# Kernel optimization log

Measured on AMD Instinct MI355X. Metric: run time of the kernel, lower is better.

Reference implementation:

```python
import math
import jax, jax.numpy as jnp
from jax import lax

D_MODEL = 1024
BATCH = 8
SEQ = 8192
DEPTH = 2

GRID_W = 64
CTX_LEN = 256
N_MIXERS = 2
N_RWKV = (DEPTH + N_MIXERS - 1) // N_MIXERS
N_MLA = DEPTH // N_MIXERS
NORM_EPS = 1e-6
RWKV_HEAD = 64
RWKV_HEADS = D_MODEL // RWKV_HEAD
DECAY_LORA = 64
ICLR_LORA = 64
GN_EPS = 64e-5
N_DIR = 2
MLA_HEADS = 16
QK_NOPE = 64
QK_ROPE = 32
V_HEAD = 64
Q_LORA = 384
KV_LORA = 256
MLA_GATE = MLA_HEADS * V_HEAD
MLA_IN = Q_LORA + KV_LORA + QK_ROPE + MLA_GATE
ROPE_THETA = 10000.0
Q_BLOCK = 128


def rmsnorm(x, g, eps=NORM_EPS):
    xf = x.astype(jnp.float32)
    y = xf * lax.rsqrt(jnp.mean(xf * xf, axis=-1, keepdims=True) + eps)
    return (y * g.astype(jnp.float32)).astype(x.dtype)


def centred_shift(h):
    prev = jnp.pad(h[:, :-1], ((0, 0), (1, 0), (0, 0)))
    nxt = jnp.pad(h[:, 1:], ((0, 0), (0, 1), (0, 0)))
    return 0.5 * (prev + nxt) - h


def rwkv_prepare(h, mu, w_in, w0, w1, w2, a0, a1, a2, k_k, k_a):
    B, T, D = h.shape
    xx = centred_shift(h)
    lerp = lambda j: h + xx * mu[j]
    heads = lambda t: t.reshape(t.shape[:-1] + (RWKV_HEADS, RWKV_HEAD))
    r = heads(lerp(0) @ w_in[0])
    k = heads(lerp(1) @ w_in[1])
    v = heads(lerp(2) @ w_in[2])
    gate = lerp(3) @ w_in[3]
    xw, xa = lerp(4), lerp(5)
    wpre = w0[:, None, None, :] + jnp.einsum('nbtr,nrd->nbtd', jnp.tanh(jnp.einsum('btd,ndr->nbtr', xw, w1)), w2)
    wpre = wpre.astype(jnp.float32)
    logw = heads(-jnp.exp(-jax.nn.softplus(-wpre) - 0.5))
    a = heads(jax.nn.sigmoid(a0[:, None, None, :] + jnp.einsum('nbtr,nrd->nbtd', jnp.einsum('btd,ndr->nbtr', xa, a1), a2)))
    kkf = (k * k_k.reshape(RWKV_HEADS, RWKV_HEAD)).astype(jnp.float32)
    kk = (kkf / jnp.maximum(jnp.linalg.norm(kkf, axis=-1, keepdims=True), 1e-12)).astype(h.dtype)
    k_dir = k[None] * (1.0 + (a - 1.0) * k_a.reshape(RWKV_HEADS, RWKV_HEAD))
    b = kk[None] * a
    return r, logw, k_dir, v, -kk, b, gate


def orient_shared(t):
    return jnp.stack([t, jnp.flip(t, 1)])


def orient_dir(t):
    return jnp.stack([t[0], jnp.flip(t[1], 1)])


def wkv_scan(r, logw, k, v, a, b, s0):
    tm = lambda t: jnp.moveaxis(t.astype(jnp.float32), 2, 0)

    def step(s, inp):
        r_t, lw_t, k_t, v_t, a_t, b_t = inp
        sa = jnp.einsum('dbhij,dbhj->dbhi', s, a_t)
        s = s * jnp.exp(lw_t)[..., None, :] + sa[..., None] * b_t[..., None, :] + v_t[..., None] * k_t[..., None, :]
        return s, jnp.einsum('dbhij,dbhj->dbhi', s, r_t)

    s_fin, y = lax.scan(step, s0, (tm(r), tm(logw), tm(k), tm(v), tm(a), tm(b)))
    return jnp.moveaxis(y, 0, 2), s_fin


def rwkv_run(prep, s0):
    r, logw, k_dir, v, a_vec, b, gate = prep
    return wkv_scan(orient_shared(r), orient_dir(logw), orient_dir(k_dir), orient_shared(v),
                    orient_shared(a_vec), orient_dir(b), s0)


def rwkv_readout(y, prep, r_k, lnx_g, lnx_b, w_out):
    r, logw, k_dir, v, a_vec, b, gate = prep
    B, T, D = gate.shape
    yf = y[0] + jnp.flip(y[1], 1)
    mean = jnp.mean(yf, axis=-1, keepdims=True)
    var = jnp.mean(jnp.square(yf - mean), axis=-1, keepdims=True)
    yn = ((yf - mean) * lax.rsqrt(var + GN_EPS)).reshape(B, T, D).astype(gate.dtype) * lnx_g + lnx_b
    bonus = jnp.sum(r[None] * k_dir * r_k, axis=(0, -1))[..., None] * v
    o = (yn + bonus.reshape(B, T, D)) * jax.nn.silu(gate)
    return o @ w_out


def rwkv_mixer(h_x, h_c, mu, w_in, w0, w1, w2, a0, a1, a2, k_k, k_a, r_k, lnx_g, lnx_b, w_out, need_ctx):
    B = h_x.shape[0]
    p_c = rwkv_prepare(h_c, mu, w_in, w0, w1, w2, a0, a1, a2, k_k, k_a)
    p_x = rwkv_prepare(h_x, mu, w_in, w0, w1, w2, a0, a1, a2, k_k, k_a)
    s0 = jnp.zeros((N_DIR, B, RWKV_HEADS, RWKV_HEAD, RWKV_HEAD), jnp.float32)
    y_c, s_c = rwkv_run(p_c, s0)
    y_x, _ = rwkv_run(p_x, s_c)
    d_x = rwkv_readout(y_x, p_x, r_k, lnx_g, lnx_b, w_out)
    d_c = rwkv_readout(y_c, p_c, r_k, lnx_g, lnx_b, w_out) if need_ctx else None
    return d_x, d_c


def axial_rope_angles(T, rows):
    row = jnp.broadcast_to(jnp.arange(rows)[:, None], (rows, GRID_W)).reshape(T).astype(jnp.float32)
    col = jnp.broadcast_to(jnp.arange(GRID_W)[None, :], (rows, GRID_W)).reshape(T).astype(jnp.float32)
    n_axis = QK_ROPE // 2
    inv = 1.0 / (ROPE_THETA ** (jnp.arange(0, n_axis, 2, dtype=jnp.float32) / n_axis))
    ang = jnp.concatenate([row[:, None] * inv, col[:, None] * inv], axis=-1)
    return jnp.cos(ang), jnp.sin(ang)


def apply_rope(x, cos, sin):
    half = QK_ROPE // 2
    x1, x2 = x[..., :half], x[..., half:]
    c = cos[:, None, :].astype(x.dtype)
    s = sin[:, None, :].astype(x.dtype)
    return jnp.concatenate([x1 * c - x2 * s, x1 * s + x2 * c], axis=-1)


def mla_project(h, w_in, q_norm_g, w_qb, kv_norm_g, w_kvb, cos=None, sin=None):
    B, T, D = h.shape
    p = h @ w_in
    q_c, kv_c, k_pe, gate = jnp.split(p, [Q_LORA, Q_LORA + KV_LORA, Q_LORA + KV_LORA + QK_ROPE], axis=-1)
    q = (rmsnorm(q_c, q_norm_g) @ w_qb).reshape(B, T, MLA_HEADS, QK_NOPE + QK_ROPE)
    kv = (rmsnorm(kv_c, kv_norm_g) @ w_kvb).reshape(B, T, MLA_HEADS, QK_NOPE + V_HEAD)
    q_nope, q_pe = q[..., :QK_NOPE], q[..., QK_NOPE:]
    k_nope, v = kv[..., :QK_NOPE], kv[..., QK_NOPE:]
    k_pe = k_pe[:, :, None, :]
    if cos is not None:
        q_pe = apply_rope(q_pe, cos, sin)
        k_pe = apply_rope(k_pe, cos, sin)
    q = jnp.concatenate([q_nope, q_pe], axis=-1)
    k = jnp.concatenate([k_nope, jnp.broadcast_to(k_pe, (B, T, MLA_HEADS, QK_ROPE))], axis=-1)
    return q, k, v, gate


def attend(q, k, v):
    s = jnp.einsum('bqhd,bkhd->bhqk', q, k, preferred_element_type=jnp.float32) * (1.0 / math.sqrt(QK_NOPE + QK_ROPE))
    p = jax.nn.softmax(s, axis=-1).astype(v.dtype)
    return jnp.einsum('bhqk,bkhd->bqhd', p, v, preferred_element_type=jnp.float32).astype(q.dtype)


def mla_mixer(h_x, h_c, cos, sin, w_in, q_norm_g, w_qb, kv_norm_g, w_kvb, w_out, need_ctx):
    B, T, D = h_x.shape
    L = h_c.shape[1]
    q_x, k_x, v_x, g_x = mla_project(h_x, w_in, q_norm_g, w_qb, kv_norm_g, w_kvb, cos, sin)
    q_c, k_c, v_c, g_c = mla_project(h_c, w_in, q_norm_g, w_qb, kv_norm_g, w_kvb)
    k_all = jnp.concatenate([k_x, k_c], axis=1)
    v_all = jnp.concatenate([v_x, v_c], axis=1)
    qb = q_x.reshape(B, T // Q_BLOCK, Q_BLOCK, MLA_HEADS, QK_NOPE + QK_ROPE).swapaxes(0, 1)
    o = lax.map(lambda qblk: attend(qblk, k_all, v_all), qb)
    o = o.swapaxes(0, 1).reshape(B, T, MLA_GATE)
    d_x = (o * jax.nn.silu(g_x)) @ w_out
    d_c = None
    if need_ctx:
        o_c = attend(q_c, k_c, v_c).reshape(B, L, MLA_GATE)
        d_c = (o_c * jax.nn.silu(g_c)) @ w_out
    return d_x, d_c


def setup_inputs(seed: int = 0) -> dict:
    key = jax.random.key(seed)
    ks = iter(jax.random.split(key, 40))
    nrm = lambda shape, scale: scale * jax.random.normal(next(ks), shape, jnp.float32)
    D, NR, NM = D_MODEL, N_RWKV, N_MLA
    return {
        'x': nrm((BATCH, SEQ, D), 1.0),
        'c': nrm((BATCH, D), 1.0),
        'ctx': nrm((BATCH, CTX_LEN, D), 1.0),
        'c_ctx': nrm((D,), 1.0),
        'norm_g': 1.0 + nrm((DEPTH, D), 0.05),
        'mod_w': nrm((DEPTH, D, 3 * D), 0.5 * D ** -0.5),
        'mod_b': nrm((DEPTH, 3 * D), 0.05),
        'rwkv_mu': jax.random.uniform(next(ks), (NR, 6, D), jnp.float32),
        'rwkv_w_in': nrm((NR, 4, D, D), D ** -0.5),
        'rwkv_w0': jax.random.uniform(next(ks), (NR, N_DIR, D), jnp.float32, -6.0, -1.0),
        'rwkv_w1': nrm((NR, N_DIR, D, DECAY_LORA), D ** -0.5),
        'rwkv_w2': nrm((NR, N_DIR, DECAY_LORA, D), 0.5 * DECAY_LORA ** -0.5),
        'rwkv_a0': nrm((NR, N_DIR, D), 0.1),
        'rwkv_a1': nrm((NR, N_DIR, D, ICLR_LORA), D ** -0.5),
        'rwkv_a2': nrm((NR, N_DIR, ICLR_LORA, D), 0.5 * ICLR_LORA ** -0.5),
        'rwkv_k_k': 0.85 + nrm((NR, D), 0.05),
        'rwkv_k_a': 1.0 + nrm((NR, D), 0.05),
        'rwkv_r_k': nrm((NR, RWKV_HEADS, RWKV_HEAD), 0.1),
        'rwkv_lnx_g': 1.0 + nrm((NR, D), 0.05),
        'rwkv_lnx_b': nrm((NR, D), 0.02),
        'rwkv_w_out': nrm((NR, D, D), D ** -0.5),
        'mla_w_in': nrm((NM, D, MLA_IN), D ** -0.5),
        'mla_q_norm_g': 1.0 + nrm((NM, Q_LORA), 0.05),
        'mla_w_qb': nrm((NM, Q_LORA, MLA_HEADS * (QK_NOPE + QK_ROPE)), Q_LORA ** -0.5),
        'mla_kv_norm_g': 1.0 + nrm((NM, KV_LORA), 0.05),
        'mla_w_kvb': nrm((NM, KV_LORA, MLA_HEADS * (QK_NOPE + V_HEAD)), KV_LORA ** -0.5),
        'mla_w_out': nrm((NM, MLA_GATE, D), MLA_GATE ** -0.5),
        'final_g': 1.0 + nrm((D,), 0.05),
    }


def reference(x, c, ctx, c_ctx, norm_g, mod_w, mod_b, rwkv_mu, rwkv_w_in, rwkv_w0, rwkv_w1, rwkv_w2,
              rwkv_a0, rwkv_a1, rwkv_a2, rwkv_k_k, rwkv_k_a, rwkv_r_k, rwkv_lnx_g, rwkv_lnx_b, rwkv_w_out,
              mla_w_in, mla_q_norm_g, mla_w_qb, mla_kv_norm_g, mla_w_kvb, mla_w_out, final_g):
    T = x.shape[1]
    ROWS = T // GRID_W
    cos, sin = axial_rope_angles(T, ROWS)
    for i in range(DEPTH):
        last = i == DEPTH - 1
        mod_x = jax.nn.silu(c) @ mod_w[i] + mod_b[i]
        mod_c = jax.nn.silu(c_ctx) @ mod_w[i] + mod_b[i]
        sh_x, sc_x, g_x = jnp.split(mod_x[:, None, :], 3, axis=-1)
        sh_c, sc_c, g_c = jnp.split(mod_c, 3, axis=-1)
        h_x = rmsnorm(x, norm_g[i]) * (1.0 + sc_x) + sh_x
        h_c = rmsnorm(ctx, norm_g[i]) * (1.0 + sc_c) + sh_c
        j = i // N_MIXERS
        if i % N_MIXERS == 0:
            d_x, d_c = rwkv_mixer(h_x, h_c, rwkv_mu[j], rwkv_w_in[j], rwkv_w0[j], rwkv_w1[j], rwkv_w2[j],
                                  rwkv_a0[j], rwkv_a1[j], rwkv_a2[j], rwkv_k_k[j], rwkv_k_a[j], rwkv_r_k[j],
                                  rwkv_lnx_g[j], rwkv_lnx_b[j], rwkv_w_out[j], not last)
        else:
            d_x, d_c = mla_mixer(h_x, h_c, cos, sin, mla_w_in[j], mla_q_norm_g[j], mla_w_qb[j],
                                 mla_kv_norm_g[j], mla_w_kvb[j], mla_w_out[j], not last)
        x = x + g_x * d_x
        if not last:
            ctx = ctx + g_c * d_c
    return rmsnorm(x, final_g)
```

## Files before the change

kernel.hip:

```cpp
#include <hip/hip_runtime.h>
#include <hip/hip_cooperative_groups.h>
#include <cstdio>
#include <cstdint>
namespace cg = cooperative_groups;

typedef unsigned short bf16_t;
typedef short bf16x8 __attribute__((ext_vector_type(8)));
typedef short s16x4 __attribute__((ext_vector_type(4)));
typedef float f32x16 __attribute__((ext_vector_type(16)));
typedef float f32x4 __attribute__((ext_vector_type(4)));
typedef float f32x2 __attribute__((ext_vector_type(2)));
typedef unsigned u32x4 __attribute__((ext_vector_type(4)));
typedef unsigned u32x2 __attribute__((ext_vector_type(2)));

constexpr int D = 1024, NB = 8, T = 8192, L = 256, TL = T + L, NTOK = NB * TL;
constexpr int NTHR = 512;

constexpr size_t U = (size_t)NTOK * 1024 * 2;
constexpr size_t OFF_H = 0, OFF_R = U, OFF_K = 2 * U, OFF_V = 3 * U, OFF_G = 4 * U, OFF_Y0 = 5 * U, OFF_Y1 = 6 * U;
constexpr size_t OFF_LORA = 7 * U;
constexpr size_t OFF_BONUS = OFF_LORA + (size_t)NTOK * 256 * 2;
constexpr size_t OFF_WIN0 = OFF_BONUS + (size_t)2 * NTOK * 16 * 4;
constexpr size_t OFF_WOUT0 = OFF_WIN0 + (size_t)4352 * 1024 * 2;
constexpr size_t OFF_WIN1 = OFF_WOUT0 + (size_t)1024 * 1024 * 2;
// ... 77 lines not shown
    if constexpr (AMODE == 1) {
      const f32x4 m0v = *(const f32x4*)(mu + k0 + scc), m1v = *(const f32x4*)(mu + k0 + scc + 4);
      const float mm[8] = {m0v[0], m0v[1], m0v[2], m0v[3], m1v[0], m1v[1], m1v[2], m1v[3]};
#pragma unroll
      for (int i = 0; i < 4; ++i) {
        const u32x4 hc = *(const u32x4*)&ra[i], hp = *(const u32x4*)&rp[i], hn = *(const u32x4*)&rn[i];
        const float fp = dprev[i] ? 0.5f : 0.f, fn = dnext[i] ? 0.5f : 0.f;
        u32x4 w;
#pragma unroll
        for (int q = 0; q < 4; ++q) {
          const float c0 = lo16(hc[q]), c1 = hi16(hc[q]);
          const float x0 = fp * lo16(hp[q]) + fn * lo16(hn[q]) - c0, x1 = fp * hi16(hp[q]) + fn * hi16(hn[q]) - c1;
          w[q] = cvtpk(c0 + x0 * mm[2 * q], c1 + x1 * mm[2 * q + 1]);
        }
        *(u32x4*)(base + (srow + 64 * i) * G_LDT + scc * 2) = w;
      }
    } else {
#pragma unroll
      for (int i = 0; i < 4; ++i) {
        *(bf16x8*)(base + (srow + 64 * i) * G_LDT + scc * 2) = ra[i];
        if constexpr (AMODE == 2) {
          const u32x4 hc = *(const u32x4*)&ra[i];
#pragma unroll
          for (int q = 0; q < 4; ++q) { const float c0 = lo16(hc[q]), c1 = hi16(hc[q]); ssq[i] += c0 * c0 + c1 * c1; }
        }
      }
    }
#pragma unroll
    for (int i = 0; i < NBR; ++i) *(bf16x8*)(base + 256 * G_LDT + (srow + 64 * i) * G_LDT + scc * 2) = rb[i];
  };
  const int nk = K >> 6;
  gload(0);
  lstore(0, 0);
  __syncthreads();
#pragma unroll 1
  for (int kt = 0; kt < nk; ++kt) {
    const int s = kt & 1;
    if (kt + 1 < nk) gload((kt + 1) * 64);
    {
      const char* Ab = lds + s * G_STAGE + (wm * (32 * MI) + r32) * G_LDT + hi * 16;
      const char* Bb = lds + s * G_STAGE + 256 * G_LDT + (wn * 64 + r32) * G_LDT + hi * 16;
#pragma unroll 2
      for (int ks = 0; ks < 4; ++ks) {
        const bf16x8 b0 = *(const bf16x8*)(Bb + ks * 32), b1 = *(const bf16x8*)(Bb + 32 * G_LDT + ks * 32);
#pragma unroll
        for (int mi = 0; mi < MI; ++mi) {
          const bf16x8 a0 = *(const bf16x8*)(Ab + mi * 32 * G_LDT + ks * 32);
          acc[mi][0] = MFMA(b0, a0, acc[mi][0]); acc[mi][1] = MFMA(b1, a0, acc[mi][1]);
        }
      }
    }
    if (kt + 1 < nk) lstore(s ^ 1, (kt + 1) * 64);
    __syncthreads();
  }
  float* ssq_l = (float*)(lds + G_SSQ_OFF);
  if constexpr (AMODE == 2) {
#pragma unroll
    for (int i = 0; i < 4; ++i) { const float v = red8(ssq[i]); if ((tid & 7) == 0) ssq_l[srow + 64 * i] = v; }
    __syncthreads();
  }
#pragma unroll
  for (int mi = 0; mi < MI; ++mi) {
    const int lrow = wm * (32 * MI) + mi * 32 + r32;
    float aux = 0.f;
    if constexpr (AMODE == 2) aux = ssq_l[lrow];
#pragma unroll
    for (int ni = 0; ni < 2; ++ni) epi(lrow, wn * 64 + ni * 32 + 4 * hi, acc[mi][ni], aux);
  }
}

struct EpiBf16 {
  bf16_t* dst; int ldd; int col0; int m0; int act; float invK;
  __device__ __forceinline__ void operator()(int lrow, int nc, const f32x16& a, float aux) const {
    float sc = 1.f;
    if (invK > 0.f) sc = rsqrtf(aux * invK + 1e-6f);
    bf16_t* p = dst + (size_t)(m0 + lrow) * ldd + col0 + nc;
#pragma unroll
    for (int g = 0; g < 4; ++g) {
      float v0 = a[4 * g] * sc, v1 = a[4 * g + 1] * sc, v2 = a[4 * g + 2] * sc, v3 = a[4 * g + 3] * sc;
      if (act) {
        v0 = 1.f - 2.f / (__expf(2.f * v0) + 1.f); v1 = 1.f - 2.f / (__expf(2.f * v1) + 1.f);
        v2 = 1.f - 2.f / (__expf(2.f * v2) + 1.f); v3 = 1.f - 2.f / (__expf(2.f * v3) + 1.f);
      }
      st_bf16x4(p + 8 * g, v0, v1, v2, v3);
    }
  }
};
struct EpiResid {
  const float* xin; float* xout; const float* gvec; int n0;
  __device__ __forceinline__ void operator()(int lrow, int nc, const f32x16& a, float) const {
    const size_t o = (size_t)lrow * 1024 + n0 + nc;
#pragma unroll
    for (int g = 0; g < 4; ++g) {
      const f32x4 xv = *(const f32x4*)(xin + o + 8 * g), gv = *(const f32x4*)(gvec + n0 + nc + 8 * g);
      f32x4 r; r[0] = xv[0] + gv[0] * a[4 * g]; r[1] = xv[1] + gv[1] * a[4 * g + 1]; r[2] = xv[2] + gv[2] * a[4 * g + 2]; r[3] = xv[3] + gv[3] * a[4 * g + 3];
      *(f32x4*)(xout + o + 8 * g) = r;
    }
  }
};
struct EpiMlaIn {
  bf16_t *QC, *KVC, *KPE, *G1; const float* rope; int n0; int m0;
  __device__ __forceinline__ void operator()(int lrow, int nc, const f32x16& a, float) const {
    const int row = m0 + lrow, gc = n0 + nc, g32 = gc & ~31;
    if (g32 == 640) {
      const int t = (m0 % TL) + lrow, hi4 = gc - 640;
      bf16_t* p = KPE + (size_t)row * 32;
      if (t < T) {
        const f32x2* tr = (const f32x2*)rope + (t >> 6) * 8 + hi4;
        const f32x2* tc = (const f32x2*)rope + (t & 63) * 8 + hi4;
        float o1[8], o2[8];
#pragma unroll
        for (int e = 0; e < 4; ++e) {
          const f32x2 cs0 = tr[e], cs1 = tc[e];
          const float x1a = a[e], x2a = a[8 + e];
          const float x1b = a[4 + e], x2b = a[12 + e];
          o1[e] = x1a * cs0[0] - x2a * cs0[1]; o2[e] = x1a * cs0[1] + x2a * cs0[0];
          o1[4 + e] = x1b * cs1[0] - x2b * cs1[1]; o2[4 + e] = x1b * cs1[1] + x2b * cs1[0];
        }
        st_bf16x4(p + hi4, o1[0], o1[1], o1[2], o1[3]);
        st_bf16x4(p + 8 + hi4, o1[4], o1[5], o1[6], o1[7]);
        st_bf16x4(p + 16 + hi4, o2[0], o2[1], o2[2], o2[3]);
        st_bf16x4(p + 24 + hi4, o2[4], o2[5], o2[6], o2[7]);
      } else {
#pragma unroll
        for (int g = 0; g < 4; ++g) st_bf16x4(p + 8 * g + hi4, a[4 * g], a[4 * g + 1], a[4 * g + 2], a[4 * g + 3]);
      }
      return;
    }
    if (g32 > 640 && g32 < 768) return;
    bf16_t* p;
    if (gc < 384) p = QC + (size_t)row * 384 + gc;
    else if (gc < 640) p = KVC + (size_t)row * 256 + (gc - 384);
    else p = G1 + (size_t)row * 1024 + (gc - 768);
#pragma unroll
    for (int g = 0; g < 4; ++g) st_bf16x4(p + 8 * g, a[4 * g], a[4 * g + 1], a[4 * g + 2], a[4 * g + 3]);
// ... 62 lines not shown
    for (int i = tid; i < 9 * 1024; i += NTHR) {
      const int bi = i >> 10, k = i & 1023;
      const float cv = bi < 8 ? p.in[1][bi * 1024 + k] : p.in[3][k];
      sil[i] = cv / (1.f + __expf(-cv));
    }
    __syncthreads();
    float* mod = (float*)(ws + OFF_MOD);
    for (int item = blockIdx.x; item < 192; item += gridDim.x) {
      const int l = item / 96, n0 = (item % 96) * 32, col = tid & 31, kg = tid >> 5;
      float acc[9];
#pragma unroll
      for (int bi = 0; bi < 9; ++bi) acc[bi] = 0.f;
      const float* wp = p.in[5] + ((size_t)l * 1024 + kg * 64) * 3072 + n0 + col;
      for (int kk = 0; kk < 64; ++kk) {
        const float w = wp[(size_t)kk * 3072];
#pragma unroll
        for (int bi = 0; bi < 9; ++bi) acc[bi] += sil[bi * 1024 + kg * 64 + kk] * w;
      }
#pragma unroll
      for (int bi = 0; bi < 9; ++bi) red[(kg * 9 + bi) * 32 + col] = acc[bi];
      __syncthreads();
      if (tid < 288) {
        const int bi = tid >> 5;
        float s = 0.f;
#pragma unroll
        for (int g = 0; g < 16; ++g) s += red[(g * 9 + bi) * 32 + col];
        mod[((size_t)l * 9 + bi) * 3072 + n0 + col] = s + p.in[6][l * 3072 + n0 + col];
      }
      __syncthreads();
    }
  }
}

__device__ void phase_norm(const float* xsrc, const float* csrc, const float* ng, const float* mod, bf16_t* H) {
  const int lane = threadIdx.x & 63, gw = blockIdx.x * 8 + (threadIdx.x >> 6), nw = gridDim.x * 8;
  for (int n = gw; n < NTOK; n += nw) {
    const int b = n / TL, t = n - b * TL;
    const float* src; int bi;
    if (t < T) { src = xsrc + ((size_t)b * T + t) * D; bi = b; } else { src = csrc + ((size_t)b * L + (t - T)) * D; bi = 8; }
    f32x4 v[4]; float ss = 0.f;
#pragma unroll
    for (int i = 0; i < 4; ++i) { v[i] = *(const f32x4*)(src + i * 256 + lane * 4); ss += v[i][0] * v[i][0] + v[i][1] * v[i][1] + v[i][2] * v[i][2] + v[i][3] * v[i][3]; }
    ss = wave_sum(ss);
    const float rstd = rsqrtf(ss * (1.f / 1024.f) + 1e-6f);
    const float* m = mod + bi * 3072;
#pragma unroll
    for (int i = 0; i < 4; ++i) {
      const int c = i * 256 + lane * 4;
      const f32x4 g4 = *(const f32x4*)(ng + c), sh = *(const f32x4*)(m + c), sc = *(const f32x4*)(m + 1024 + c);
      float o[4];
#pragma unroll
      for (int e = 0; e < 4; ++e) o[e] = v[i][e] * rstd * g4[e] * (1.f + sc[e]) + sh[e];
      st_bf16x4(H + (size_t)n * 1024 + c, o[0], o[1], o[2], o[3]);
    }
  }
}

constexpr int LERP3_SPLIT = 63488;
__device__ __forceinline__ bf16_t* lerp_base(const Params& p, int j, int row) {
  if (j == 0) return (bf16_t*)(p.ws + OFF_Y0);
  if (j == 1) return (bf16_t*)(p.ws + OFF_Y1);
  if (j == 2) return (bf16_t*)p.out;
  if (row < LERP3_SPLIT) return (bf16_t*)p.out + (size_t)NTOK * 1024;
  return (bf16_t*)(p.ws + WS_END) - (size_t)LERP3_SPLIT * 1024;
}
__device__ __forceinline__ void norm_row(const Params& p, const float* mod, int n, int lane, float (&h)[16]) {
  const int b = n / TL, t = n - b * TL;
  const float* src; int bi;
  if (t < T) { src = p.in[0] + ((size_t)b * T + t) * D; bi = b; } else { src = p.in[2] + ((size_t)b * L + (t - T)) * D; bi = 8; }
  f32x4 v[4]; float ss = 0.f;
#pragma unroll
  for (int i = 0; i < 4; ++i) { v[i] = *(const f32x4*)(src + i * 256 + lane * 4); ss += v[i][0] * v[i][0] + v[i][1] * v[i][1] + v[i][2] * v[i][2] + v[i][3] * v[i][3]; }
  ss = wave_sum(ss);
  const float rstd = rsqrtf(ss * (1.f / 1024.f) + 1e-6f);
  const float* m = mod + bi * 3072;
#pragma unroll
  for (int i = 0; i < 4; ++i) {
    const int c = i * 256 + lane * 4;
    const f32x4 g4 = *(const f32x4*)(p.in[4] + c), sh = *(const f32x4*)(m + c), sc = *(const f32x4*)(m + 1024 + c);
#pragma unroll
    for (int e = 0; e < 4; ++e) {
      const float hv = v[i][e] * rstd * g4[e] * (1.f + sc[e]) + sh[e];
      h[4 * i + e] = __uint_as_float(cvtpk(hv, 0.f) << 16);
    }
  }
}
__device__ void phase_norm_lerp(const Params& p, const float* mod) {
  const int lane = threadIdx.x & 63, gw = blockIdx.x * 8 + (threadIdx.x >> 6), nw = gridDim.x * 8;
  const int per = (NTOK + nw - 1) / nw;
  const int r0 = gw * per, r1 = (r0 + per < NTOK) ? r0 + per : NTOK;
  if (r0 >= r1) return;
  bf16_t* H = (bf16_t*)(p.ws + OFF_H);
  float mu[4][16];
#pragma unroll
  for (int j = 0; j < 4; ++j)
#pragma unroll
    for (int i = 0; i < 4; ++i) {
      const f32x4 m4 = *(const f32x4*)(p.in[7] + j * 1024 + i * 256 + lane * 4);
      mu[j][4 * i] = m4[0]; mu[j][4 * i + 1] = m4[1]; mu[j][4 * i + 2] = m4[2]; mu[j][4 * i + 3] = m4[3];
    }
  float hp[16], hc[16], hn[16];
  if (r0 > 0) norm_row(p, mod, r0 - 1, lane, hp);
  else {
#pragma unroll
    for (int e = 0; e < 16; ++e) hp[e] = 0.f;
  }
  norm_row(p, mod, r0, lane, hc);
  for (int n = r0; n < r1; ++n) {
    const int t = n % TL;
    if (n + 1 < NTOK) norm_row(p, mod, n + 1, lane, hn);
    else {
#pragma unroll
      for (int e = 0; e < 16; ++e) hn[e] = 0.f;
    }
    const float fp = (t != 0 && t != T) ? 0.5f : 0.f, fn = (t != T - 1 && t != TL - 1) ? 0.5f : 0.f;
#pragma unroll
    for (int i = 0; i < 4; ++i) st_bf16x4(H + (size_t)n * 1024 + i * 256 + lane * 4, hc[4 * i], hc[4 * i + 1], hc[4 * i + 2], hc[4 * i + 3]);
#pragma unroll
    for (int j = 0; j < 4; ++j) {
      bf16_t* dst = lerp_base(p, j, n) + (size_t)n * 1024 + lane * 4;
#pragma unroll
      for (int i = 0; i < 4; ++i) {
        float o[4];
#pragma unroll
        for (int e = 0; e < 4; ++e) { const float c = hc[4 * i + e]; o[e] = c + (fp * hp[4 * i + e] + fn * hn[4 * i + e] - c) * mu[j][4 * i + e]; }
        st_bf16x4(dst + i * 256, o[0], o[1], o[2], o[3]);
      }
    }
#pragma unroll
    for (int e = 0; e < 16; ++e) { hp[e] = hc[e]; hc[e] = hn[e]; }
  }
}

__device__ void phase_final(float* out, const float* fg) {
  const int lane = threadIdx.x & 63, gw = blockIdx.x * 8 + (threadIdx.x >> 6), nw = gridDim.x * 8;
  for (int n = gw; n < NB * T; n += nw) {
    float* src = out + (size_t)n * D;
    f32x4 v[4]; float ss = 0.f;
#pragma unroll
    for (int i = 0; i < 4; ++i) { v[i] = *(const f32x4*)(src + i * 256 + lane * 4); ss += v[i][0] * v[i][0] + v[i][1] * v[i][1] + v[i][2] * v[i][2] + v[i][3] * v[i][3]; }
    ss = wave_sum(ss);
    const float rstd = rsqrtf(ss * (1.f / 1024.f) + 1e-6f);
#pragma unroll
    for (int i = 0; i < 4; ++i) {
      const int c = i * 256 + lane * 4;
      const f32x4 g4 = *(const f32x4*)(fg + c);
      f32x4 o;
#pragma unroll
      for (int e = 0; e < 4; ++e) o[e] = v[i][e] * rstd * g4[e];
      *(f32x4*)(src + c) = o;
    }
  }
}

__device__ __forceinline__ int scan_row(int g, int d, int b) {
  if (g < L) { const int tt = d ? (L - 1 - g) : g; return b * TL + T + tt; }
  g -= L; const int tt = d ? (T - 1 - g) : g; return b * TL + tt;
}
constexpr int SC_WD = 0, SC_AR = 8192, SC_BK = SC_AR + 33 * 256, SC_VV = SC_BK + 32768, SC_BUF = SC_VV + 8192;
constexpr int SC_IC = 2 * SC_BUF, SC_YB = SC_IC + 8192, SC_DUMP = SC_YB + 2 * 33 * 256, SC_END = SC_DUMP + 256;
#define MFMA16(a, b, c) __builtin_amdgcn_mfma_f32_16x16x32_bf16((a), (b), (c), 0, 0, 0)
struct ScCoef { u32x4 a0, a1; f32x4 w0, w1, w2, w3; u32x4 k0, k1, k2, k3; float vi; };
__device__ __forceinline__ ScCoef sc_ld(const char* buf, int t, int arOff, int wOff, int bkOff, int vOff) {
  ScCoef c;
  const char* ar = buf + SC_AR + t * 256 + arOff;
  c.a0 = *(const u32x4*)(ar); c.a1 = *(const u32x4*)(ar + 64);
  const char* wd = buf + SC_WD + t * 256 + wOff;
  c.w0 = *(const f32x4*)(wd); c.w1 = *(const f32x4*)(wd + 64); c.w2 = *(const f32x4*)(wd + 128); c.w3 = *(const f32x4*)(wd + 192);
  const char* bk = buf + SC_BK + t * 1024 + bkOff;
  c.k0 = *(const u32x4*)(bk); c.k1 = *(const u32x4*)(bk + 256); c.k2 = *(const u32x4*)(bk + 512); c.k3 = *(const u32x4*)(bk + 768);
  c.vi = *(const float*)(buf + SC_VV + t * 256 + vOff);
  return c;
}
__device__ void phase_scan(const Params& p, char* lds) {
  unsigned char* ws = p.ws;
  const int tid = threadIdx.x, lane = tid & 63, wid = __builtin_amdgcn_readfirstlane(tid >> 6), r32 = lane & 31, hi = lane >> 5;
  const bf16_t* Rg = (const bf16_t*)(ws + OFF_R); const bf16_t* Kg = (const bf16_t*)(ws + OFF_K); const bf16_t* Vg = (const bf16_t*)(ws + OFF_V);
  const bf16_t* Lg = (const bf16_t*)(ws + OFF_LORA);
  constexpr int NCH = TL / 32;
  for (int sidx = blockIdx.x; sidx < 256; sidx += gridDim.x) {
    const int d = sidx >> 7, b = (sidx >> 4) & 7, h = sidx & 15;
    bf16_t* Yg = (bf16_t*)(ws + (d ? OFF_Y1 : OFF_Y0));
    if (wid < 4) {
      const int cw = wid, c16 = lane & 15, q = lane >> 4;
// ... 322 lines not shown
    _Pragma("unroll") for (int dd = 0; dd < 2; ++dd) _Pragma("unroll") for (int r = 0; r < 16; ++r) o[dd][r] *= al_l[crow(r, hi)]; } } while (0)
    f32x16 pA0, pA1, pB0, pB1; float mnA, mnB, alA, alB; bf16x8 pa0, pa1, pa2, pa3;
    constexpr int NT = TL / 64;
    SLOAD(0, 0); asm volatile("s_waitcnt vmcnt(0)" ::: "memory"); SWRITE(0, 0); __syncthreads();
    at_qkt(pA0, pA1, K_lds, qr, r32, hi); at_partialSM(pA0, pA1, m_reg, mnA, alA);
    SLOAD(1, 64); SLOAD(0, 128);
    SWAIT(); SWRITE(1, 1); __syncthreads();
    for (int j = 1; j + 1 < NT; j += 2) {
      SBAR(); at_qkt(pB0, pB1, K_lds + AT_SHMK, qr, r32, hi);
      at_finishSM(pA0, pA1, alA, l_reg, pa0, pa1, pa2, pa3); SBAR();
      SLOAD(1, (j + 2) * 64); SBAR();
      pv_d0(o, vb0, pa0, pa1, pa2, pa3); at_partialSM(pB0, pB1, m_reg, mnB, alB);
      __syncthreads(); SWAIT(); SWRITE(0, 0);
      RESC(alB); __syncthreads();
      SBAR(); at_qkt(pA0, pA1, K_lds, qr, r32, hi);
      at_finishSM(pB0, pB1, alB, l_reg, pa0, pa1, pa2, pa3); SBAR();
      if (j + 3 < NT) SLOAD(0, (j + 3) * 64); SBAR();
      pv_d0(o, vb0 + AT_SHMV, pa0, pa1, pa2, pa3); at_partialSM(pA0, pA1, m_reg, mnA, alA);
      __syncthreads(); SWAIT(); SWRITE(1, 1);
      RESC(alA); __syncthreads();
    }
    SBAR(); at_qkt(pB0, pB1, K_lds + AT_SHMK, qr, r32, hi);
    at_finishSM(pA0, pA1, alA, l_reg, pa0, pa1, pa2, pa3); SBAR();
    pv_d0(o, vb0, pa0, pa1, pa2, pa3); at_partialSM(pB0, pB1, m_reg, mnB, alB);
    __syncthreads(); RESC(alB);
    at_finishSM(pB0, pB1, alB, l_reg, pa0, pa1, pa2, pa3); SBAR();
    pv_d0(o, vb0 + AT_SHMV, pa0, pa1, pa2, pa3);
    if (hi == 0) li_l[r32] = l_reg;
    asm volatile("s_waitcnt lgkmcnt(0)" ::: "memory");
    float rli[16];
#pragma unroll
    for (int r = 0; r < 16; ++r) rli[r] = __builtin_amdgcn_rcpf(li_l[crow(r, hi)]);
    bf16_t* Gw = G1 + (row0 + qblk * 256 + wid * 32) * 1024 + h * 64 + r32;
#pragma unroll
    for (int r = 0; r < 16; ++r) {
      const int orow = crow(r, hi);
#pragma unroll
      for (int d0 = 0; d0 < 2; ++d0) {
        bf16_t* gp = Gw + (size_t)orow * 1024 + d0 * 32;
        const float gt = bf2f(*gp);
        *gp = f2bf(o[d0][r] * rli[r] * gt * sigmoidf_(gt));
      }
    }
    __syncthreads();
#undef SLOAD
#undef SWRITE
#undef SWAIT
#undef RESC
  }
}

__global__ __launch_bounds__(NTHR, 1) void fwd_megakernel(Params p) {
  extern __shared__ __attribute__((aligned(16))) char lds[];
  cg::grid_group grid = cg::this_grid();
  unsigned char* ws = p.ws;
  bf16_t* H = (bf16_t*)(ws + OFF_H);
  float* mod = (float*)(ws + OFF_MOD);
  float* CTX1 = (float*)(ws + OFF_CTX1);

  phase_prologue(p, lds);
  grid.sync();
  phase_norm_lerp(p, mod);
  grid.sync();
  {
    const bf16_t* WIN0 = (const bf16_t*)(ws + OFF_WIN0);
    const int nbig = 264 * 16;
    for (int tile = blockIdx.x; tile < nbig + 264 * 2; tile += gridDim.x) {
      EpiBf16 e; e.invK = 0.f;
      if (tile < nbig) {
        const int mt = tile >> 4, jn = tile & 15, j = jn >> 2, n4 = jn & 3, m0 = mt * 256;
        e.dst = (bf16_t*)(ws + OFF_R + (size_t)j * U); e.ldd = 1024; e.col0 = n4 * 256; e.act = 0; e.m0 = m0;
        gemm_tile<0, 256>(lerp_base(p, j, m0), 1024, WIN0 + (size_t)(j * 1024 + n4 * 256) * 1024, 1024, m0, nullptr, lds, e);
      } else {
        const int t2 = tile - nbig, mt = t2 >> 1, nt = 32 + (t2 & 1), m0 = mt * 256;
        e.dst = (bf16_t*)(ws + OFF_LORA); e.ldd = 256; e.col0 = (nt - 32) * 128; e.act = (nt == 32) ? 1 : 0; e.m0 = m0;
        gemm_tile<1, 128>(H, 1024, WIN0 + (size_t)nt * 128 * 1024, 1024, m0, p.in[7] + (nt - 28) * 1024, lds, e);
      }
    }
  }
  grid.sync();
  phase_scan(p, lds);
  grid.sync();
  phase_readout(p);
  grid.sync();
  {
    const bf16_t* A = (const bf16_t*)(ws + OFF_G); const bf16_t* W = (const bf16_t*)(ws + OFF_WOUT0);
    for (int tile = blockIdx.x; tile < 264 * 4; tile += gridDim.x) {
      const int mt = tile >> 2, nt = tile & 3, m0 = mt * 256;
      const int b = m0 / TL, t0 = m0 - b * TL;
      EpiResid e;
      if (t0 < T) { const size_t orow = (size_t)b * T + t0; e.xin = p.in[0] + orow * 1024; e.xout = p.out + orow * 1024; e.gvec = mod + (size_t)b * 3072 + 2048; }
      else { const size_t orow = (size_t)b * L + (t0 - T); e.xin = p.in[2] + orow * 1024; e.xout = CTX1 + orow * 1024; e.gvec = mod + (size_t)8 * 3072 + 2048; }
      e.n0 = nt * 256;
      gemm_tile<0, 256>(A, 1024, W + (size_t)nt * 256 * 1024, 1024, m0, nullptr, lds, e);
    }
  }
  grid.sync();
  phase_norm(p.out, CTX1, p.in[4] + 1024, mod + 9 * 3072, H);
  grid.sync();
  {
    const bf16_t* W = (const bf16_t*)(ws + OFF_WIN1);
    for (int tile = blockIdx.x; tile < 264 * 7; tile += gridDim.x) {
      const int mt = tile / 7, nt = tile % 7, m0 = mt * 256;
      EpiMlaIn e; e.QC = (bf16_t*)(ws + OFF_QC); e.KVC = (bf16_t*)(ws + OFF_KVC); e.KPE = (bf16_t*)(ws + OFF_KPE); e.G1 = (bf16_t*)(ws + OFF_G1);
      e.rope = (const float*)(ws + OFF_ROPE); e.n0 = nt * 256; e.m0 = m0;
      gemm_tile<0, 256>(H, 1024, W + (size_t)nt * 256 * 1024, 1024, m0, nullptr, lds, e);
    }
  }
  grid.sync();
  {
    const bf16_t* WQ = (const bf16_t*)(ws + OFF_WQB); const bf16_t* WKV = (const bf16_t*)(ws + OFF_WKVB);
    const int nq = 256 * 6, nkv = 264 * 8;
    for (int tile = blockIdx.x; tile < nq + nkv; tile += gridDim.x) {
      EpiBf16 e; e.act = 0;
      if (tile < nq) {
        const int mt2 = tile / 6, nt = tile % 6, b = mt2 >> 5, m0 = b * TL + (mt2 & 31) * 256;
        e.dst = (bf16_t*)(ws + OFF_Q); e.ldd = 1536; e.col0 = nt * 256; e.m0 = m0; e.invK = 1.f / 384.f;
        gemm_tile<2, 256>((const bf16_t*)(ws + OFF_QC), 384, WQ + (size_t)nt * 256 * 384, 384, m0, nullptr, lds, e);
      } else {
        const int t2 = tile - nq, mt = t2 >> 3, nt = t2 & 7, m0 = mt * 256;
        e.dst = (bf16_t*)(ws + OFF_KV); e.ldd = 2048; e.col0 = nt * 256; e.m0 = m0; e.invK = 1.f / 256.f;
        gemm_tile<2, 256>((const bf16_t*)(ws + OFF_KVC), 256, WKV + (size_t)nt * 256 * 256, 256, m0, nullptr, lds, e);
      }
    }
  }
  grid.sync();
  phase_attn(p, lds);
  grid.sync();
  {
    const bf16_t* A = (const bf16_t*)(ws + OFF_G1); const bf16_t* W = (const bf16_t*)(ws + OFF_WOUT1);
    for (int tile = blockIdx.x; tile < 256 * 4; tile += gridDim.x) {
      const int mt2 = tile >> 2, nt = tile & 3, b = mt2 >> 5, t0 = (mt2 & 31) * 256, m0 = b * TL + t0;
      const size_t orow = (size_t)b * T + t0;
      EpiResid e; e.xin = p.out + orow * 1024; e.xout = p.out + orow * 1024; e.gvec = mod + (size_t)(9 + b) * 3072 + 2048; e.n0 = nt * 256;
      gemm_tile<0, 256>(A, 1024, W + (size_t)nt * 256 * 1024, 1024, m0, nullptr, lds, e);
    }
  }
  grid.sync();
  phase_final(p.out, p.in[27]);
}

extern "C" void kernel_launch(void* const* d_in, const int* in_sizes, int n_in, void* d_out, int out_size, void* d_ws, size_t ws_size, hipStream_t stream) {
  static int grid_blocks = 0;
  if (grid_blocks == 0) {
    if (n_in != 28 || ws_size < WS_END + (size_t)(NTOK - LERP3_SPLIT) * 2048 || out_size != NB * T * D) { fprintf(stderr, "kernel_launch: unexpected shapes (n_in %d, ws %zu need %zu, out %d)\n", n_in, ws_size, (size_t)WS_END, out_size); grid_blocks = -1; return; }
    int dev = 0, cus = 0, per_cu = 0;
    hipGetDevice(&dev);
    hipDeviceGetAttribute(&cus, hipDeviceAttributeMultiprocessorCount, dev);
    if (hipFuncSetAttribute((const void*)fwd_megakernel, hipFuncAttributeMaxDynamicSharedMemorySize, LDS_BYTES) != hipSuccess) { fprintf(stderr, "kernel_launch: hipFuncSetAttribute failed\n"); grid_blocks = -1; return; }
    hipOccupancyMaxActiveBlocksPerMultiprocessor(&per_cu, (const void*)fwd_megakernel, NTHR, LDS_BYTES);
    if (per_cu < 1) { fprintf(stderr, "kernel_launch: occupancy query says %d blocks per CU\n", per_cu); per_cu = 1; }
    (void)hipGetLastError();
    grid_blocks = cus;
    if (grid_blocks > 256) grid_blocks = 256;
    grid_blocks &= ~7;
  }
  if (grid_blocks <= 0) return;
  Params p{};
  for (int i = 0; i < 28; ++i) p.in[i] = (const float*)d_in[i];
  p.out = (float*)d_out; p.ws = (unsigned char*)d_ws;
  void* args[] = {&p};
  hipError_t e = hipLaunchCooperativeKernel((const void*)fwd_megakernel, dim3(grid_blocks), dim3(NTHR), args, LDS_BYTES, stream);
  if (e != hipSuccess) fprintf(stderr, "cooperative launch failed: %s (grid %d)\n", hipGetErrorString(e), grid_blocks);
}
```

Baseline: 8.624 ms.

## Deepen GEMM prefetch, software-pipeline norm rows, and walk tiles per XCD

The GEMM main loop now keeps a global load two k-steps ahead and writes the next stage to LDS before the MFMAs of the current stage, not after them. The norm, lerp and final-norm row loops prefetch the next rows into registers and hoist the gain vectors out of the loop. GEMM tile scheduling is remapped so each XCD walks a contiguous block of tiles grouped by 8 M-tiles, aiming at better L2 reuse. The epilogues batch their loads before their stores. This raises register pressure and changes the order in which split phases (such as lora after the big GEMM) are scheduled.

```diff
diff --git a/kernel.hip b/kernel.hip
--- a/kernel.hip
+++ b/kernel.hip
@@ -133,11 +133,13 @@
   const int nk = K >> 6;
   gload(0);
   lstore(0, 0);
+  if (nk > 1) gload(64);
   __syncthreads();
 #pragma unroll 1
   for (int kt = 0; kt < nk; ++kt) {
     const int s = kt & 1;
-    if (kt + 1 < nk) gload((kt + 1) * 64);
+    if (kt + 1 < nk) lstore(s ^ 1, (kt + 1) * 64);
+    if (kt + 2 < nk) gload((kt + 2) * 64);
     {
       const char* Ab = lds + s * G_STAGE + (wm * (32 * MI) + r32) * G_LDT + hi * 16;
       const char* Bb = lds + s * G_STAGE + 256 * G_LDT + (wn * 64 + r32) * G_LDT + hi * 16;
@@ -151,7 +153,6 @@
         }
       }
     }
-    if (kt + 1 < nk) lstore(s ^ 1, (kt + 1) * 64);
     __syncthreads();
   }
   float* ssq_l = (float*)(lds + G_SSQ_OFF);
@@ -165,14 +166,14 @@
     const int lrow = wm * (32 * MI) + mi * 32 + r32;
     float aux = 0.f;
     if constexpr (AMODE == 2) aux = ssq_l[lrow];
-#pragma unroll
-    for (int ni = 0; ni < 2; ++ni) epi(lrow, wn * 64 + ni * 32 + 4 * hi, acc[mi][ni], aux);
+    epi(lrow, wn * 64 + 4 * hi, acc[mi][0], acc[mi][1], aux);
   }
 }
 
 struct EpiBf16 {
   bf16_t* dst; int ldd; int col0; int m0; int act; float invK;
-  __device__ __forceinline__ void operator()(int lrow, int nc, const f32x16& a, float aux) const {
+  __device__ __forceinline__ void operator()(int lrow, int nc, const f32x16& a0, const f32x16& a1, float aux) const { one(lrow, nc, a0, aux); one(lrow, nc + 32, a1, aux); }
+  __device__ __forceinline__ void one(int lrow, int nc, const f32x16& a, float aux) const {
     float sc = 1.f;
     if (invK > 0.f) sc = rsqrtf(aux * invK + 1e-6f);
     bf16_t* p = dst + (size_t)(m0 + lrow) * ldd + col0 + nc;
@@ -189,19 +190,28 @@
 };
 struct EpiResid {
   const float* xin; float* xout; const float* gvec; int n0;
-  __device__ __forceinline__ void operator()(int lrow, int nc, const f32x16& a, float) const {
+  __device__ __forceinline__ void operator()(int lrow, int nc, const f32x16& a0, const f32x16& a1, float) const {
     const size_t o = (size_t)lrow * 1024 + n0 + nc;
+    f32x4 xv[8], gv[8];
 #pragma unroll
     for (int g = 0; g < 4; ++g) {
-      const f32x4 xv = *(const f32x4*)(xin + o + 8 * g), gv = *(const f32x4*)(gvec + n0 + nc + 8 * g);
-      f32x4 r; r[0] = xv[0] + gv[0] * a[4 * g]; r[1] = xv[1] + gv[1] * a[4 * g + 1]; r[2] = xv[2] + gv[2] * a[4 * g + 2]; r[3] = xv[3] + gv[3] * a[4 * g + 3];
-      *(f32x4*)(xout + o + 8 * g) = r;
-    }
+      xv[g] = *(const f32x4*)(xin + o + 8 * g); xv[4 + g] = *(const f32x4*)(xin + o + 32 + 8 * g);
+      gv[g] = *(const f32x4*)(gvec + n0 + nc + 8 * g); gv[4 + g] = *(const f32x4*)(gvec + n0 + nc + 32 + 8 * g);
+    }
+    f32x4 r[8];
+#pragma unroll
+    for (int g = 0; g < 4; ++g)
+#pragma unroll
+      for (int e = 0; e < 4; ++e) { r[g][e] = xv[g][e] + gv[g][e] * a0[4 * g + e]; r[4 + g][e] = xv[4 + g][e] + gv[4 + g][e] * a1[4 * g + e]; }
+    asm volatile("" ::: "memory");
+#pragma unroll
+    for (int g = 0; g < 4; ++g) { *(f32x4*)(xout + o + 8 * g) = r[g]; *(f32x4*)(xout + o + 32 + 8 * g) = r[4 + g]; }
   }
 };
 struct EpiMlaIn {
   bf16_t *QC, *KVC, *KPE, *G1; const float* rope; int n0; int m0;
-  __device__ __forceinline__ void operator()(int lrow, int nc, const f32x16& a, float) const {
+  __device__ __forceinline__ void operator()(int lrow, int nc, const f32x16& a0, const f32x16& a1, float) const { one(lrow, nc, a0); one(lrow, nc + 32, a1); }
+  __device__ __forceinline__ void one(int lrow, int nc, const f32x16& a) const {
     const int row = m0 + lrow, gc = n0 + nc, g32 = gc & ~31;
     if (g32 == 640) {
       const int t = (m0 % TL) + lrow, hi4 = gc - 640;
@@ -330,27 +340,42 @@
   }
 }
 
+__device__ __forceinline__ const float* row_src(const float* xsrc, const float* csrc, int n, int& bi) {
+  const int b = n / TL, t = n - b * TL;
+  if (t < T) { bi = b; return xsrc + ((size_t)b * T + t) * D; }
+  bi = 8; return csrc + ((size_t)b * L + (t - T)) * D;
+}
 __device__ void phase_norm(const float* xsrc, const float* csrc, const float* ng, const float* mod, bf16_t* H) {
   const int lane = threadIdx.x & 63, gw = blockIdx.x * 8 + (threadIdx.x >> 6), nw = gridDim.x * 8;
+  f32x4 g4[4];
+#pragma unroll
+  for (int i = 0; i < 4; ++i) g4[i] = *(const f32x4*)(ng + i * 256 + lane * 4);
+  f32x4 va[4], vb[4]; int bia = 0, bib = 0;
+  if (gw < NTOK) { const float* src = row_src(xsrc, csrc, gw, bia);
+#pragma unroll
+    for (int i = 0; i < 4; ++i) va[i] = *(const f32x4*)(src + i * 256 + lane * 4); }
   for (int n = gw; n < NTOK; n += nw) {
-    const int b = n / TL, t = n - b * TL;
-    const float* src; int bi;
-    if (t < T) { src = xsrc + ((size_t)b * T + t) * D; bi = b; } else { src = csrc + ((size_t)b * L + (t - T)) * D; bi = 8; }
-    f32x4 v[4]; float ss = 0.f;
-#pragma unroll
-    for (int i = 0; i < 4; ++i) { v[i] = *(const f32x4*)(src + i * 256 + lane * 4); ss += v[i][0] * v[i][0] + v[i][1] * v[i][1] + v[i][2] * v[i][2] + v[i][3] * v[i][3]; }
+    if (n + nw < NTOK) { const float* src = row_src(xsrc, csrc, n + nw, bib);
+#pragma unroll
+      for (int i = 0; i < 4; ++i) vb[i] = *(const f32x4*)(src + i * 256 + lane * 4); }
+    float ss = 0.f;
+#pragma unroll
+    for (int i = 0; i < 4; ++i) ss += va[i][0] * va[i][0] + va[i][1] * va[i][1] + va[i][2] * va[i][2] + va[i][3] * va[i][3];
     ss = wave_sum(ss);
     const float rstd = rsqrtf(ss * (1.f / 1024.f) + 1e-6f);
-    const float* m = mod + bi * 3072;
+    const float* m = mod + bia * 3072;
 #pragma unroll
     for (int i = 0; i < 4; ++i) {
       const int c = i * 256 + lane * 4;
-      const f32x4 g4 = *(const f32x4*)(ng + c), sh = *(const f32x4*)(m + c), sc = *(const f32x4*)(m + 1024 + c);
+      const f32x4 sh = *(const f32x4*)(m + c), sc = *(const f32x4*)(m + 1024 + c);
       float o[4];
 #pragma unroll
-      for (int e = 0; e < 4; ++e) o[e] = v[i][e] * rstd * g4[e] * (1.f + sc[e]) + sh[e];
+      for (int e = 0; e < 4; ++e) o[e] = va[i][e] * rstd * g4[i][e] * (1.f + sc[e]) + sh[e];
       st_bf16x4(H + (size_t)n * 1024 + c, o[0], o[1], o[2], o[3]);
     }
+#pragma unroll
+    for (int i = 0; i < 4; ++i) va[i] = vb[i];
+    bia = bib;
   }
 }
 
@@ -362,23 +387,26 @@
   if (row < LERP3_SPLIT) return (bf16_t*)p.out + (size_t)NTOK * 1024;
   return (bf16_t*)(p.ws + WS_END) - (size_t)LERP3_SPLIT * 1024;
 }
-__device__ __forceinline__ void norm_row(const Params& p, const float* mod, int n, int lane, float (&h)[16]) {
-  const int b = n / TL, t = n - b * TL;
-  const float* src; int bi;
-  if (t < T) { src = p.in[0] + ((size_t)b * T + t) * D; bi = b; } else { src = p.in[2] + ((size_t)b * L + (t - T)) * D; bi = 8; }
-  f32x4 v[4]; float ss = 0.f;
-#pragma unroll
-  for (int i = 0; i < 4; ++i) { v[i] = *(const f32x4*)(src + i * 256 + lane * 4); ss += v[i][0] * v[i][0] + v[i][1] * v[i][1] + v[i][2] * v[i][2] + v[i][3] * v[i][3]; }
+struct RowX { f32x4 v[4]; int bi; };
+__device__ __forceinline__ void ld_row(const Params& p, int n, int lane, RowX& r) {
+  const float* src = row_src(p.in[0], p.in[2], n, r.bi);
+#pragma unroll
+  for (int i = 0; i < 4; ++i) r.v[i] = *(const f32x4*)(src + i * 256 + lane * 4);
+}
+__device__ __forceinline__ void fin_row(const float* mod, const f32x4 (&g4)[4], int lane, const RowX& r, float (&h)[16]) {
+  float ss = 0.f;
+#pragma unroll
+  for (int i = 0; i < 4; ++i) ss += r.v[i][0] * r.v[i][0] + r.v[i][1] * r.v[i][1] + r.v[i][2] * r.v[i][2] + r.v[i][3] * r.v[i][3];
   ss = wave_sum(ss);
   const float rstd = rsqrtf(ss * (1.f / 1024.f) + 1e-6f);
-  const float* m = mod + bi * 3072;
+  const float* m = mod + r.bi * 3072;
 #pragma unroll
   for (int i = 0; i < 4; ++i) {
     const int c = i * 256 + lane * 4;
-    const f32x4 g4 = *(const f32x4*)(p.in[4] + c), sh = *(const f32x4*)(m + c), sc = *(const f32x4*)(m + 1024 + c);
+    const f32x4 sh = *(const f32x4*)(m + c), sc = *(const f32x4*)(m + 1024 + c);
 #pragma unroll
     for (int e = 0; e < 4; ++e) {
-      const float hv = v[i][e] * rstd * g4[e] * (1.f + sc[e]) + sh[e];
+      const float hv = r.v[i][e] * rstd * g4[i][e] * (1.f + sc[e]) + sh[e];
       h[4 * i + e] = __uint_as_float(cvtpk(hv, 0.f) << 16);
     }
   }
@@ -389,6 +417,9 @@
   const int r0 = gw * per, r1 = (r0 + per < NTOK) ? r0 + per : NTOK;
   if (r0 >= r1) return;
   bf16_t* H = (bf16_t*)(p.ws + OFF_H);
+  f32x4 g4[4];
+#pragma unroll
+  for (int i = 0; i < 4; ++i) g4[i] = *(const f32x4*)(p.in[4] + i * 256 + lane * 4);
   float mu[4][16];
 #pragma unroll
   for (int j = 0; j < 4; ++j)
@@ -398,15 +429,22 @@
       mu[j][4 * i] = m4[0]; mu[j][4 * i + 1] = m4[1]; mu[j][4 * i + 2] = m4[2]; mu[j][4 * i + 3] = m4[3];
     }
   float hp[16], hc[16], hn[16];
-  if (r0 > 0) norm_row(p, mod, r0 - 1, lane, hp);
+  RowX xa, xb, xc;
+  if (r0 > 0) { ld_row(p, r0 - 1, lane, xc); }
+  ld_row(p, r0, lane, xa);
+  if (r0 + 1 < NTOK) ld_row(p, r0 + 1, lane, xb);
+  if (r0 > 0) fin_row(mod, g4, lane, xc, hp);
   else {
 #pragma unroll
     for (int e = 0; e < 16; ++e) hp[e] = 0.f;
   }
-  norm_row(p, mod, r0, lane, hc);
+  fin_row(mod, g4, lane, xa, hc);
+  xa = xb;
+  if (r0 + 2 < NTOK) ld_row(p, r0 + 2, lane, xb);
   for (int n = r0; n < r1; ++n) {
     const int t = n % TL;
-    if (n + 1 < NTOK) norm_row(p, mod, n + 1, lane, hn);
+    if (n + 3 < NTOK) ld_row(p, n + 3, lane, xc);
+    if (n + 1 < NTOK) fin_row(mod, g4, lane, xa, hn);
     else {
 #pragma unroll
       for (int e = 0; e < 16; ++e) hn[e] = 0.f;
@@ -427,27 +465,37 @@
     }
 #pragma unroll
     for (int e = 0; e < 16; ++e) { hp[e] = hc[e]; hc[e] = hn[e]; }
+    xa = xb; xb = xc;
   }
 }
 
 __device__ void phase_final(float* out, const float* fg) {
   const int lane = threadIdx.x & 63, gw = blockIdx.x * 8 + (threadIdx.x >> 6), nw = gridDim.x * 8;
+  f32x4 g4[4];
+#pragma unroll
+  for (int i = 0; i < 4; ++i) g4[i] = *(const f32x4*)(fg + i * 256 + lane * 4);
+  f32x4 va[4], vb[4];
+  if (gw < NB * T) {
+#pragma unroll
+    for (int i = 0; i < 4; ++i) va[i] = *(const f32x4*)(out + (size_t)gw * D + i * 256 + lane * 4); }
   for (int n = gw; n < NB * T; n += nw) {
-    float* src = out + (size_t)n * D;
-    f32x4 v[4]; float ss = 0.f;
-#pragma unroll
-    for (int i = 0; i < 4; ++i) { v[i] = *(const f32x4*)(src + i * 256 + lane * 4); ss += v[i][0] * v[i][0] + v[i][1] * v[i][1] + v[i][2] * v[i][2] + v[i][3] * v[i][3]; }
+    if (n + nw < NB * T) {
+#pragma unroll
+      for (int i = 0; i < 4; ++i) vb[i] = *(const f32x4*)(out + (size_t)(n + nw) * D + i * 256 + lane * 4); }
+    float ss = 0.f;
+#pragma unroll
+    for (int i = 0; i < 4; ++i) ss += va[i][0] * va[i][0] + va[i][1] * va[i][1] + va[i][2] * va[i][2] + va[i][3] * va[i][3];
     ss = wave_sum(ss);
     const float rstd = rsqrtf(ss * (1.f / 1024.f) + 1e-6f);
 #pragma unroll
     for (int i = 0; i < 4; ++i) {
-      const int c = i * 256 + lane * 4;
-      const f32x4 g4 = *(const f32x4*)(fg + c);
       f32x4 o;
 #pragma unroll
-      for (int e = 0; e < 4; ++e) o[e] = v[i][e] * rstd * g4[e];
-      *(f32x4*)(src + c) = o;
-    }
+      for (int e = 0; e < 4; ++e) o[e] = va[i][e] * rstd * g4[i][e];
+      *(f32x4*)(out + (size_t)n * D + i * 256 + lane * 4) = o;
+    }
+#pragma unroll
+    for (int i = 0; i < 4; ++i) va[i] = vb[i];
   }
 }
 
@@ -836,14 +884,17 @@
 #pragma unroll
     for (int r = 0; r < 16; ++r) rli[r] = __builtin_amdgcn_rcpf(li_l[crow(r, hi)]);
     bf16_t* Gw = G1 + (row0 + qblk * 256 + wid * 32) * 1024 + h * 64 + r32;
+    bf16_t gin[32];
+#pragma unroll
+    for (int r = 0; r < 16; ++r) { gin[2 * r] = Gw[(size_t)crow(r, hi) * 1024]; gin[2 * r + 1] = Gw[(size_t)crow(r, hi) * 1024 + 32]; }
+    asm volatile("" ::: "memory");
 #pragma unroll
     for (int r = 0; r < 16; ++r) {
       const int orow = crow(r, hi);
 #pragma unroll
       for (int d0 = 0; d0 < 2; ++d0) {
-        bf16_t* gp = Gw + (size_t)orow * 1024 + d0 * 32;
-        const float gt = bf2f(*gp);
-        *gp = f2bf(o[d0][r] * rli[r] * gt * sigmoidf_(gt));
+        const float gt = bf2f(gin[2 * r + d0]);
+        Gw[(size_t)orow * 1024 + d0 * 32] = f2bf(o[d0][r] * rli[r] * gt * sigmoidf_(gt));
       }
     }
     __syncthreads();
@@ -853,6 +904,16 @@
 #undef RESC
   }
 }
+
+struct XcdWalk {
+  int start, count, step, idx;
+  __device__ __forceinline__ void init(int ntiles) {
+    const int x = blockIdx.x & 7, base = ntiles >> 3, rem = ntiles & 7;
+    count = base + (x < rem ? 1 : 0); start = x * base + (x < rem ? x : rem); step = gridDim.x >> 3; idx = blockIdx.x >> 3;
+  }
+  __device__ __forceinline__ bool next(int& o) { if (idx >= count) return false; o = start + idx; idx += step; return true; }
+};
+__device__ __forceinline__ void tile_mn(int o, int NT, int& mt, int& nt) { const int g = o >> 3; mt = (g / NT) * 8 + (o & 7); nt = g % NT; }
 
 __global__ __launch_bounds__(NTHR, 1) void fwd_megakernel(Params p) {
   extern __shared__ __attribute__((aligned(16))) char lds[];
@@ -869,14 +930,22 @@
   {
     const bf16_t* WIN0 = (const bf16_t*)(ws + OFF_WIN0);
     const int nbig = 264 * 16;
-    for (int tile = blockIdx.x; tile < nbig + 264 * 2; tile += gridDim.x) {
+    XcdWalk wk; wk.init(nbig); int o;
+    while (wk.next(o)) {
       EpiBf16 e; e.invK = 0.f;
-      if (tile < nbig) {
-        const int mt = tile >> 4, jn = tile & 15, j = jn >> 2, n4 = jn & 3, m0 = mt * 256;
+      {
+        int mt, jn; tile_mn(o, 16, mt, jn);
+        const int j = jn >> 2, n4 = jn & 3, m0 = mt * 256;
         e.dst = (bf16_t*)(ws + OFF_R + (size_t)j * U); e.ldd = 1024; e.col0 = n4 * 256; e.act = 0; e.m0 = m0;
         gemm_tile<0, 256>(lerp_base(p, j, m0), 1024, WIN0 + (size_t)(j * 1024 + n4 * 256) * 1024, 1024, m0, nullptr, lds, e);
-      } else {
-        const int t2 = tile - nbig, mt = t2 >> 1, nt = 32 + (t2 & 1), m0 = mt * 256;
+      }
+    }
+    wk.init(264 * 2);
+    while (wk.next(o)) {
+      EpiBf16 e; e.invK = 0.f;
+      {
+        int mt, n2; tile_mn(o, 2, mt, n2);
+        const int nt = 32 + n2, m0 = mt * 256;
         e.dst = (bf16_t*)(ws + OFF_LORA); e.ldd = 256; e.col0 = (nt - 32) * 128; e.act = (nt == 32) ? 1 : 0; e.m0 = m0;
         gemm_tile<1, 128>(H, 1024, WIN0 + (size_t)nt * 128 * 1024, 1024, m0, p.in[7] + (nt - 28) * 1024, lds, e);
       }
@@ -889,8 +958,10 @@
   grid.sync();
   {
     const bf16_t* A = (const bf16_t*)(ws + OFF_G); const bf16_t* W = (const bf16_t*)(ws + OFF_WOUT0);
-    for (int tile = blockIdx.x; tile < 264 * 4; tile += gridDim.x) {
-      const int mt = tile >> 2, nt = tile & 3, m0 = mt * 256;
+    XcdWalk wk; wk.init(264 * 4); int o;
+    while (wk.next(o)) {
+      int mt, nt; tile_mn(o, 4, mt, nt);
+      const int m0 = mt * 256;
       const int b = m0 / TL, t0 = m0 - b * TL;
       EpiResid e;
       if (t0 < T) { const size_t orow = (size_t)b * T + t0; e.xin = p.in[0] + orow * 1024; e.xout = p.out + orow * 1024; e.gvec = mod + (size_t)b * 3072 + 2048; }
@@ -904,8 +975,10 @@
   grid.sync();
   {
     const bf16_t* W = (const bf16_t*)(ws + OFF_WIN1);
-    for (int tile = blockIdx.x; tile < 264 * 7; tile += gridDim.x) {
-      const int mt = tile / 7, nt = tile % 7, m0 = mt * 256;
+    XcdWalk wk; wk.init(264 * 7); int o;
+    while (wk.next(o)) {
+      int mt, nt; tile_mn(o, 7, mt, nt);
+      const int m0 = mt * 256;
       EpiMlaIn e; e.QC = (bf16_t*)(ws + OFF_QC); e.KVC = (bf16_t*)(ws + OFF_KVC); e.KPE = (bf16_t*)(ws + OFF_KPE); e.G1 = (bf16_t*)(ws + OFF_G1);
       e.rope = (const float*)(ws + OFF_ROPE); e.n0 = nt * 256; e.m0 = m0;
       gemm_tile<0, 256>(H, 1024, W + (size_t)nt * 256 * 1024, 1024, m0, nullptr, lds, e);
@@ -915,14 +988,22 @@
   {
     const bf16_t* WQ = (const bf16_t*)(ws + OFF_WQB); const bf16_t* WKV = (const bf16_t*)(ws + OFF_WKVB);
     const int nq = 256 * 6, nkv = 264 * 8;
-    for (int tile = blockIdx.x; tile < nq + nkv; tile += gridDim.x) {
+    XcdWalk wk; wk.init(nq); int o;
+    while (wk.next(o)) {
       EpiBf16 e; e.act = 0;
-      if (tile < nq) {
-        const int mt2 = tile / 6, nt = tile % 6, b = mt2 >> 5, m0 = b * TL + (mt2 & 31) * 256;
+      {
+        int mt2, nt; tile_mn(o, 6, mt2, nt);
+        const int b = mt2 >> 5, m0 = b * TL + (mt2 & 31) * 256;
         e.dst = (bf16_t*)(ws + OFF_Q); e.ldd = 1536; e.col0 = nt * 256; e.m0 = m0; e.invK = 1.f / 384.f;
         gemm_tile<2, 256>((const bf16_t*)(ws + OFF_QC), 384, WQ + (size_t)nt * 256 * 384, 384, m0, nullptr, lds, e);
-      } else {
-        const int t2 = tile - nq, mt = t2 >> 3, nt = t2 & 7, m0 = mt * 256;
+      }
+    }
+    wk.init(nkv);
+    while (wk.next(o)) {
+      EpiBf16 e; e.act = 0;
+      {
+        int mt, nt; tile_mn(o, 8, mt, nt);
+        const int m0 = mt * 256;
         e.dst = (bf16_t*)(ws + OFF_KV); e.ldd = 2048; e.col0 = nt * 256; e.m0 = m0; e.invK = 1.f / 256.f;
         gemm_tile<2, 256>((const bf16_t*)(ws + OFF_KVC), 256, WKV + (size_t)nt * 256 * 256, 256, m0, nullptr, lds, e);
       }
@@ -933,8 +1014,10 @@
   grid.sync();
   {
     const bf16_t* A = (const bf16_t*)(ws + OFF_G1); const bf16_t* W = (const bf16_t*)(ws + OFF_WOUT1);
-    for (int tile = blockIdx.x; tile < 256 * 4; tile += gridDim.x) {
-      const int mt2 = tile >> 2, nt = tile & 3, b = mt2 >> 5, t0 = (mt2 & 31) * 256, m0 = b * TL + t0;
+    XcdWalk wk; wk.init(256 * 4); int o;
+    while (wk.next(o)) {
+      int mt2, nt; tile_mn(o, 4, mt2, nt);
+      const int b = mt2 >> 5, t0 = (mt2 & 31) * 256, m0 = b * TL + t0;
       const size_t orow = (size_t)b * T + t0;
       EpiResid e; e.xin = p.out + orow * 1024; e.xout = p.out + orow * 1024; e.gvec = mod + (size_t)(9 + b) * 3072 + 2048; e.n0 = nt * 256;
       gemm_tile<0, 256>(A, 1024, W + (size_t)nt * 256 * 1024, 1024, m0, nullptr, lds, e);
```

Measured after the change: 8.432 ms. -2.2%, faster.
